# Performance work log

Hardware: AMD Instinct MI355X
Metric: run time of the kernel (lower is better)

The kernel has to match this reference:

```python
"""Hybrid bidirectional encoder block (1 layer): parallel gated token mixers + conv-gated MLP.

Input  x: (BATCH, SEQ, D_MODEL) float32.  Output: (BATCH, SEQ, D_MODEL).
Token-mixer sub-layer (sandwich RMSNorm):
  h = RMSNorm(x); z = h @ W_in  (one combined projection, columns split among
  attention q/k/v heads, short-conv u/B/C channels and the two branch gates)
  A: GQA, per-head RMS-normalised q/k, 2-D axial rotary (row = t // GRID_W,
     col = t % GRID_W), bidirectional, swept in 128-query blocks -> P_a -> D_MODEL
  B: short gated conv  B * dwconv3(C * u) -> P_b -> D_MODEL
  merge = sigmoid(g_a) * A + sigmoid(g_b) * B ; out = RMSNorm(merge @ W_out)
Channel-mixer sub-layer (sandwich RMSNorm): GLU MLP with centred depthwise
width-3 conv on the gate path before GELU.
"""
import jax, jax.numpy as jnp
from jax import lax
import numpy as np

D_MODEL = 1024
BATCH = 16
SEQ = 2048
DEPTH = 1

N_HEADS = 8
N_KV_HEADS = 2
HEAD_DIM = 128
Q_BLOCK = 128
GRID_W = 64
ROPE_THETA = 10000.0
AXIS_ROPE_DIM = HEAD_DIM // 2
D_CONV = D_MODEL
CONV_W = 3
D_FF = 2816
EPS = 1e-6
Q_W = N_HEADS * HEAD_DIM
KV_W = N_KV_HEADS * HEAD_DIM
IN_COLS = Q_W + 2 * KV_W + 3 * D_CONV + 2 * D_MODEL


def rmsnorm(x, g):
    xf = x.astype(jnp.float32)
    y = xf * lax.rsqrt(jnp.mean(xf * xf, axis=-1, keepdims=True) + EPS)
    return (y * g.astype(jnp.float32)).astype(x.dtype)


def dwconv3(x, w):
    xp = jnp.pad(x, ((0, 0), (1, 1), (0, 0)))
    return xp[:, :-2] * w[0] + xp[:, 1:-1] * w[1] + xp[:, 2:] * w[2]


def rope_tables(pos):
    half = AXIS_ROPE_DIM // 2
    freqs = ROPE_THETA ** (-jnp.arange(half, dtype=jnp.float32) / half)
    ang = pos[:, None] * freqs[None, :]
    ang = jnp.concatenate([ang, ang], axis=-1)
    return jnp.cos(ang), jnp.sin(ang)


def apply_rot(x, cos, sin):
    d = x.shape[-1] // 2
    rot = jnp.concatenate([-x[..., d:], x[..., :d]], axis=-1)
    c = cos[:, None, :].astype(x.dtype)
    s = sin[:, None, :].astype(x.dtype)
    return x * c + rot * s


def rope2d(x, tabs):
    cos_r, sin_r, cos_c, sin_c = tabs
    xr = apply_rot(x[..., :AXIS_ROPE_DIM], cos_r, sin_r)
    xc = apply_rot(x[..., AXIS_ROPE_DIM:], cos_c, sin_c)
    return jnp.concatenate([xr, xc], axis=-1)


def blocked_gqa(q, k, v):
    B, S = q.shape[0], q.shape[1]
    nblk = S // Q_BLOCK
    G = N_HEADS // N_KV_HEADS
    scale = HEAD_DIM ** -0.5
    qb = q.reshape(B, nblk, Q_BLOCK, N_KV_HEADS, G, HEAD_DIM).transpose(1, 0, 3, 4, 2, 5)
    kt = k.transpose(0, 2, 1, 3)
    vt = v.transpose(0, 2, 1, 3)

    def one_block(qblk):
        s = jnp.einsum('bkgqd,bksd->bkgqs', qblk, kt, preferred_element_type=jnp.float32) * scale
        p = jax.nn.softmax(s, axis=-1)
        return jnp.einsum('bkgqs,bksd->bkgqd', p.astype(vt.dtype), vt)

    o = lax.map(one_block, qb)
    return o.transpose(1, 0, 4, 2, 3, 5).reshape(B, S, N_HEADS * HEAD_DIM)


def mixer_sublayer(x, tabs, pre_g, w_in, gate_b, q_norm_g, k_norm_g, conv_w,
                   w_attn_proj, w_conv_proj, w_out, post_g):
    B, S, _ = x.shape
    h = rmsnorm(x, pre_g)
    z = h @ w_in
    splits = np.cumsum([Q_W, KV_W, KV_W, D_CONV, D_CONV, D_CONV, D_MODEL]).tolist()
    q, k, v, u, b_gate, c_gate, ga, gb = jnp.split(z, splits, axis=-1)
    q = rmsnorm(q.reshape(B, S, N_HEADS, HEAD_DIM), q_norm_g)
    k = rmsnorm(k.reshape(B, S, N_KV_HEADS, HEAD_DIM), k_norm_g)
    v = v.reshape(B, S, N_KV_HEADS, HEAD_DIM)
    q = rope2d(q, tabs)
    k = rope2d(k, tabs)
    y_a = blocked_gqa(q, k, v) @ w_attn_proj
    y_b = (b_gate * dwconv3(c_gate * u, conv_w)) @ w_conv_proj
    g_a = jax.nn.sigmoid(ga + gate_b[:D_MODEL])
    g_b = jax.nn.sigmoid(gb + gate_b[D_MODEL:])
    out = (g_a * y_a + g_b * y_b) @ w_out
    return rmsnorm(out, post_g)


def ffn_sublayer(x, pre_g, w_up, conv_w, w_down, post_g):
    h = rmsnorm(x, pre_g)
    up = h @ w_up
    a, b = jnp.split(up, 2, axis=-1)
    hidden = jax.nn.gelu(dwconv3(a, conv_w), approximate=True) * b
    return rmsnorm(hidden @ w_down, post_g)


def setup_inputs(seed: int = 0) -> dict:
    key = jax.random.key(seed)
    ks = jax.random.split(key, 16)
    nrm = lambda k, shape, s: jax.random.normal(k, shape, jnp.float32) * s
    gain = lambda k, n: 1.0 + nrm(k, (DEPTH, n), 0.02)
    return {
        "x": nrm(ks[0], (BATCH, SEQ, D_MODEL), 1.0),
        "mix_pre_g": gain(ks[1], D_MODEL),
        "w_in": nrm(ks[2], (DEPTH, D_MODEL, IN_COLS), D_MODEL ** -0.5),
        "gate_b": nrm(ks[3], (DEPTH, 2 * D_MODEL), 0.01),
        "q_norm_g": gain(ks[4], HEAD_DIM),
        "k_norm_g": gain(ks[5], HEAD_DIM),
        "mix_conv_w": nrm(ks[6], (DEPTH, CONV_W, D_CONV), CONV_W ** -0.5),
        "w_attn_proj": nrm(ks[7], (DEPTH, Q_W, D_MODEL), Q_W ** -0.5),
        "w_conv_proj": nrm(ks[8], (DEPTH, D_CONV, D_MODEL), D_CONV ** -0.5),
        "w_out": nrm(ks[9], (DEPTH, D_MODEL, D_MODEL), D_MODEL ** -0.5),
        "mix_post_g": gain(ks[10], D_MODEL),
        "ffn_pre_g": gain(ks[11], D_MODEL),
        "w_up": nrm(ks[12], (DEPTH, D_MODEL, 2 * D_FF), D_MODEL ** -0.5),
        "ffn_conv_w": nrm(ks[13], (DEPTH, CONV_W, D_FF), CONV_W ** -0.5),
        "w_down": nrm(ks[14], (DEPTH, D_FF, D_MODEL), D_FF ** -0.5),
        "ffn_post_g": gain(ks[15], D_MODEL),
    }


def reference(x, mix_pre_g, w_in, gate_b, q_norm_g, k_norm_g, mix_conv_w,
              w_attn_proj, w_conv_proj, w_out, mix_post_g, ffn_pre_g, w_up,
              ffn_conv_w, w_down, ffn_post_g):
    S = x.shape[1]
    ROWS = S // GRID_W
    rows, cols = jnp.meshgrid(jnp.arange(ROWS), jnp.arange(GRID_W), indexing='ij')
    row_pos = rows.reshape(-1).astype(jnp.float32)
    col_pos = cols.reshape(-1).astype(jnp.float32)
    cos_r, sin_r = rope_tables(row_pos)
    cos_c, sin_c = rope_tables(col_pos)
    tabs = (cos_r, sin_r, cos_c, sin_c)
    for l in range(DEPTH):
        x = x + mixer_sublayer(x, tabs, mix_pre_g[l], w_in[l], gate_b[l], q_norm_g[l],
                               k_norm_g[l], mix_conv_w[l], w_attn_proj[l], w_conv_proj[l],
                               w_out[l], mix_post_g[l])
        x = x + ffn_sublayer(x, ffn_pre_g[l], w_up[l], ffn_conv_w[l], w_down[l], ffn_post_g[l])
    return x
```

## Files before the change

### kernel.hip

```cpp
#include <hip/hip_runtime.h>
#include <hip/hip_cooperative_groups.h>
#include <cstdio>
#include <cstdint>
namespace cg = cooperative_groups;

constexpr int DM = 1024, NBATCH = 16, SEQ = 2048, MTOK = NBATCH * SEQ;
constexpr int NH = 8, NKV = 2, HD = 128, DFF = 2816, INC = 6656;
constexpr float RMS_EPS = 1e-6f;

namespace pg8 {
#define PG8_LAS __attribute__((address_space(3)))
typedef unsigned short bf16_t;
typedef short bf16x8 __attribute__((ext_vector_type(8)));
typedef float f32x4 __attribute__((ext_vector_type(4)));
typedef unsigned u32x4 __attribute__((ext_vector_type(4)));
constexpr int BM = 256, BK = 64, HALF = 128, HTB = HALF * BK * 2  , STAGE_BYTES = 8 * HTB, NXCD = 8, WGM = 8;

__host__ __device__ __forceinline__ int lds_byte(int r, int c) { const int st = (r >> 4) * 2 + (c >> 5), rr = r & 15, cc = c & 31, ob = rr * 64 + cc * 2; return st * 1024 + (ob ^ (((ob >> 9) & 1) << 5)); }
__host__ __device__ __forceinline__ void stage_rc(int b, int& R, int& C) { const int st = b / 1024, sb = b % 1024, swz = sb ^ (((sb >> 9) & 1) << 5); R = (st >> 1) * 16 + swz / 64; C = (st & 1) * 32 + (swz % 64) / 2; }
__host__ __device__ __forceinline__ int perm32(int rho) { const int n = rho >> 4, i = rho & 15; return 8 * (i >> 2) + 4 * n + (i & 3); }

struct Unit { int pm, pn; };
struct Gemm { const bf16_t* A; const bf16_t* Bt; int M, N, K; };

// ... 283 lines not shown
__device__ __forceinline__ void finishSM(f32x16& p0, f32x16& p1, float alpha, float& l_reg, bf16x8& pa0, bf16x8& pa1, bf16x8& pa2, bf16x8& pa3) {
  for (int r = 0; r < 16; ++r) p1[r] = __builtin_amdgcn_exp2f(p1[r]);
  float ps = 0; for (int r = 0; r < 16; ++r) ps += p0[r]; for (int r = 0; r < 16; ++r) ps += p1[r];
  { auto rr = __builtin_amdgcn_permlane32_swap(__float_as_uint(ps), __float_as_uint(ps), false, false);
    ps = __uint_as_float(rr[0]) + __uint_as_float(rr[1]); }
  l_reg = l_reg * alpha + ps;
#define PK4(P, BASE, OUT) do { unsigned a0 = cvtpk(P[BASE + 0], P[BASE + 1]), a1 = cvtpk(P[BASE + 2], P[BASE + 3]);   \
    unsigned b0 = cvtpk(P[BASE + 4], P[BASE + 5]), b1 = cvtpk(P[BASE + 6], P[BASE + 7]);                              \
    auto r0 = __builtin_amdgcn_permlane32_swap(a0, b0, false, false); auto r1 = __builtin_amdgcn_permlane32_swap(a1, b1, false, false); \
    u32x4 w = {r0[0], r1[0], r0[1], r1[1]}; OUT = *reinterpret_cast<bf16x8*>(&w); } while (0)
  PK4(p0, 0, pa0); PK4(p0, 8, pa1); PK4(p1, 0, pa2); PK4(p1, 8, pa3);
#undef PK4
}
__device__ __forceinline__ void qkt(f32x16& p0, f32x16& p1, const bf16* Ks, const bf16x8* qr, int r32, int hi) {
  p0 = f32x16{}; p1 = f32x16{};
  for (int d0 = 0; d0 < 8; ++d0) { int cb = (d0 * 16 + hi * 8) * 2;
    bf16x8 b0 = *reinterpret_cast<const bf16x8*>((const char*)Ks + KSWZ(r32, cb));
    bf16x8 b1 = *reinterpret_cast<const bf16x8*>((const char*)Ks + KSWZ(32 + r32, cb));
    p0 = __builtin_amdgcn_mfma_f32_32x32x16_bf16(b0, qr[d0], p0, 0, 0, 0);
    p1 = __builtin_amdgcn_mfma_f32_32x32x16_bf16(b1, qr[d0], p1, 0, 0, 0); }
}
__device__ __forceinline__ int v_st(int k, int c) { const int kk = (k & ~0xC) | ((k & 4) << 1) | ((k & 8) >> 1); return ((kk >> 3) * 4 + (c >> 5)) * 512 + ((kk & 7) * 32 + (c & 31)) * 2; }
__device__ __forceinline__ int v_rd_base(int lane) { return ((lane & 3) << 3) | (((lane >> 2) & 3) << 6) | (((lane >> 4) & 1) << 5) | (((lane >> 5) & 1) << 8); }
constexpr int v_rd_off(int d0, int ks, int half) { return d0 * 512 + ks * 4096 + half * 2048; }
template <int OFF> __device__ __forceinline__ s16x4 tr_read(int vb) {
  s16x4 r; asm volatile("ds_read_b64_tr_b16 %0, %1 offset:%2" : "=&v"(r) : "v"(vb), "i"(OFF) : "memory"); return r;
}
template <int D0> __device__ __forceinline__ void pv_one(f32x16& od, int vb, bf16x8 pa0, bf16x8 pa1, bf16x8 pa2, bf16x8 pa3) {
  const s16x4 l0 = tr_read<v_rd_off(D0, 0, 0)>(vb), h0 = tr_read<v_rd_off(D0, 0, 1)>(vb), l1 = tr_read<v_rd_off(D0, 1, 0)>(vb), h1 = tr_read<v_rd_off(D0, 1, 1)>(vb);
  const s16x4 l2 = tr_read<v_rd_off(D0, 2, 0)>(vb), h2 = tr_read<v_rd_off(D0, 2, 1)>(vb), l3 = tr_read<v_rd_off(D0, 3, 0)>(vb), h3 = tr_read<v_rd_off(D0, 3, 1)>(vb);
  asm volatile("s_waitcnt lgkmcnt(0)" ::: "memory"); SBAR();
#define PK(L, H) (bf16x8){L[0], L[1], L[2], L[3], H[0], H[1], H[2], H[3]}
  od = __builtin_amdgcn_mfma_f32_32x32x16_bf16(pa0, PK(l0, h0), od, 0, 0, 0);
  od = __builtin_amdgcn_mfma_f32_32x32x16_bf16(pa1, PK(l1, h1), od, 0, 0, 0);
  od = __builtin_amdgcn_mfma_f32_32x32x16_bf16(pa2, PK(l2, h2), od, 0, 0, 0);
  od = __builtin_amdgcn_mfma_f32_32x32x16_bf16(pa3, PK(l3, h3), od, 0, 0, 0);
#undef PK
}
__device__ __forceinline__ void pv_d0(f32x16* o, int vb, bf16x8 pa0, bf16x8 pa1, bf16x8 pa2, bf16x8 pa3) {
  pv_one<0>(o[0], vb, pa0, pa1, pa2, pa3); pv_one<1>(o[1], vb, pa0, pa1, pa2, pa3); pv_one<2>(o[2], vb, pa0, pa1, pa2, pa3); pv_one<3>(o[3], vb, pa0, pa1, pa2, pa3);
}

__device__ __forceinline__ void attn_unit(const bf16* Qb, const bf16* __restrict__ Kh, const bf16* __restrict__ Vh, bf16* Ob, int t0,
                                          const float* __restrict__ qg, const float* __restrict__ rope, int seq, char* lds) {
  const int tid = threadIdx.x, wid = tid >> 6, lane = tid & 63, r32 = lane & 31, hi = lane >> 5;
  bf16* V_lds = (bf16*)lds; bf16* K_lds = (bf16*)(lds + 2 * SHM_V);
  float* ws = (float*)(lds + 2 * SHM_V + 2 * SHM_K) + wid * 64; float* li_l = ws; float* al_l = ws + 32;
  float m_reg = -1e30f, l_reg = 0; f32x16 o[4] = {}; bf16x8 qr[8];
  {
    const bf16* Qw = Qb + (long)(wid * QBLK + r32) * LDQ + hi * 8;
    float qf[8][8]; float ss = 0.f;
#pragma unroll
    for (int d0 = 0; d0 < 8; ++d0) { const bf16x8 raw = ld8(Qw + d0 * 16);
#pragma unroll
      for (int j = 0; j < 8; ++j) { qf[d0][j] = __uint_as_float(((unsigned)(unsigned short)raw[j]) << 16); ss += qf[d0][j] * qf[d0][j]; } }
    { auto rr = __builtin_amdgcn_permlane32_swap(__float_as_uint(ss), __float_as_uint(ss), false, false); ss = __uint_as_float(rr[0]) + __uint_as_float(rr[1]); }
    const float rs = 1.0f / sqrtf(ss * (1.0f / 128.0f) + RMS_EPS);
#pragma unroll
    for (int d0 = 0; d0 < 8; ++d0) { const f32x4 g0 = *(const f32x4*)(qg + d0 * 16 + hi * 8), g1 = *(const f32x4*)(qg + d0 * 16 + hi * 8 + 4);
#pragma unroll
      for (int j = 0; j < 4; ++j) { qf[d0][j] *= rs * g0[j]; qf[d0][4 + j] *= rs * g1[j]; } }
    const int t = t0 + wid * QBLK + r32;
#pragma unroll
    for (int half = 0; half < 2; ++half) { const int pos = half ? (t & 63) : (t >> 6);
#pragma unroll
      for (int dd = 0; dd < 2; ++dd) { const float* tp = rope + ((size_t)pos * 32 + dd * 16 + hi * 8) * 2; const int d0 = 4 * half + dd;
#pragma unroll
        for (int j2 = 0; j2 < 4; ++j2) { const f32x4 cs = *(const f32x4*)(tp + 4 * j2);
#pragma unroll
          for (int e = 0; e < 2; ++e) { const int j = 2 * j2 + e; const float c = cs[2 * e], s = cs[2 * e + 1], a = qf[d0][j], b = qf[d0 + 2][j];
            qf[d0][j] = a * c - b * s; qf[d0 + 2][j] = b * c + a * s; } } } }
#pragma unroll
    for (int d0 = 0; d0 < 8; ++d0) { u32x4 w = {cvtpk(qf[d0][0], qf[d0][1]), cvtpk(qf[d0][2], qf[d0][3]), cvtpk(qf[d0][4], qf[d0][5]), cvtpk(qf[d0][6], qf[d0][7])}; qr[d0] = *reinterpret_cast<bf16x8*>(&w); }
  }
  const int sr = tid >> 4, sc = (tid & 15) * 8, vst0 = v_st(sr, sc), vst1 = v_st(32 + sr, sc);
  const int vb0 = (int)(uintptr_t)V_lds + v_rd_base(lane);
  struct { bf16x8 vs0, vs1, ks0, ks1; } sr_[2];
#define SLOAD(i, k0) do { sr_[i].vs0 = ld8(&Vh[(long)((k0) + sr) * LDK + sc]); sr_[i].vs1 = ld8(&Vh[(long)((k0) + 32 + sr) * LDK + sc]); \
    sr_[i].ks0 = ld8(&Kh[(long)((k0) + sr) * LDK + sc]); sr_[i].ks1 = ld8(&Kh[(long)((k0) + 32 + sr) * LDK + sc]); } while (0)
#define SWRITE(b, i) do { *(bf16x8*)((char*)V_lds + (b) * SHM_V + vst0) = sr_[i].vs0;          \
    *(bf16x8*)((char*)V_lds + (b) * SHM_V + vst1) = sr_[i].vs1; int kc = sc * 2;               \
    *(bf16x8*)((char*)K_lds + (b) * SHM_K + KSWZ(sr, kc)) = sr_[i].ks0;                       \
    *(bf16x8*)((char*)K_lds + (b) * SHM_K + KSWZ(32 + sr, kc)) = sr_[i].ks1; } while (0)
#define SWAIT() asm volatile("s_waitcnt vmcnt(4)" ::: "memory")
#define RESC(a) do { if (__any((a) < 1.f)) { if (hi == 0) al_l[r32] = (a); asm volatile("s_waitcnt lgkmcnt(0)" ::: "memory"); \
    for (int d = 0; d < 4; ++d) for (int r = 0; r < 16; ++r) o[d][r] *= al_l[crow(r, hi)]; } } while (0)
  f32x16 pA0, pA1, pB0, pB1; float mnA, mnB, alA, alB; bf16x8 pa0, pa1, pa2, pa3; const int NT = seq / KVBLK;
  constexpr int SE = 0, SO = 1;
  SLOAD(SE, 0); asm volatile("s_waitcnt vmcnt(0)" ::: "memory"); SWRITE(0, SE); __syncthreads();
  qkt(pA0, pA1, K_lds, qr, r32, hi); partialSM(pA0, pA1, m_reg, mnA, alA);
  SLOAD(SO, KVBLK); if (2 < NT) SLOAD(SE, 2 * KVBLK);
  SWAIT(); SWRITE(1, SO); __syncthreads();
  for (int j = 1; j + 1 < NT; j += 2) {
    SBAR(); qkt(pB0, pB1, (bf16*)((char*)K_lds + SHM_K), qr, r32, hi);
    finishSM(pA0, pA1, alA, l_reg, pa0, pa1, pa2, pa3); SBAR();
    SLOAD(SO, (j + 2) * KVBLK); SBAR();
    pv_d0(o, vb0, pa0, pa1, pa2, pa3); partialSM(pB0, pB1, m_reg, mnB, alB);
    __syncthreads(); SWAIT(); SWRITE(0, SE);
    RESC(alB); __syncthreads();
    SBAR(); qkt(pA0, pA1, K_lds, qr, r32, hi);
    finishSM(pB0, pB1, alB, l_reg, pa0, pa1, pa2, pa3); SBAR();
    if (j + 3 < NT) SLOAD(SE, (j + 3) * KVBLK); SBAR();
    pv_d0(o, vb0 + (int)SHM_V, pa0, pa1, pa2, pa3); partialSM(pA0, pA1, m_reg, mnA, alA);
    __syncthreads(); SWAIT(); SWRITE(1, SO);
    RESC(alA); __syncthreads();
  }
  SBAR(); qkt(pB0, pB1, (bf16*)((char*)K_lds + SHM_K), qr, r32, hi);
  finishSM(pA0, pA1, alA, l_reg, pa0, pa1, pa2, pa3); SBAR();
  pv_d0(o, vb0, pa0, pa1, pa2, pa3); partialSM(pB0, pB1, m_reg, mnB, alB);
  __syncthreads(); RESC(alB);
  finishSM(pB0, pB1, alB, l_reg, pa0, pa1, pa2, pa3); SBAR();
  pv_d0(o, vb0 + (int)SHM_V, pa0, pa1, pa2, pa3);
  if (hi == 0) li_l[r32] = l_reg; asm volatile("s_waitcnt lgkmcnt(0)" ::: "memory");
  float rli[16];
#pragma unroll
  for (int r = 0; r < 16; ++r) rli[r] = __builtin_amdgcn_rcpf(li_l[crow(r, hi)]);
  __syncthreads();
  { int sb = wid * 8192 + hi * 1024 + r32 * 2; asm volatile("" : "+v"(sb));
    char* stg = lds + sb;
#pragma unroll
    for (int r = 0; r < 16; ++r) {
#pragma unroll
      for (int d0 = 0; d0 < 4; ++d0) *(bf16*)(stg + ((r & 3) + 8 * (r >> 2)) * 256 + d0 * 64) = (bf16)(cvtpk(o[d0][r] * rli[r], 0.f) & 0xffffu); }
    asm volatile("s_waitcnt lgkmcnt(0)" ::: "memory");
    int rb = wid * 8192 + (lane >> 4) * 256 + (lane & 15) * 16; asm volatile("" : "+v"(rb));
    bf16* Ow = Ob + (long)(wid * QBLK + (lane >> 4)) * LDO + (lane & 15) * 8;
#pragma unroll
    for (int i = 0; i < 8; ++i) { const u32x4 v = *(const u32x4*)(lds + rb + i * 1024); *(u32x4*)(Ow + (long)(i * 4) * LDO) = v; } }
  __syncthreads();
#undef SLOAD
#undef SWRITE
#undef SWAIT
#undef RESC
}
#undef KSWZ
#undef SBAR
}

#define LAS __attribute__((address_space(3)))
typedef unsigned short bf16;
typedef unsigned v4u __attribute__((ext_vector_type(4)));
typedef float f32x4 __attribute__((ext_vector_type(4)));
constexpr size_t MiB = 1u << 20;
constexpr size_t WS_WIN = 0, WS_WCAT = 13 * MiB, WS_WOUT = 17 * MiB, WS_WUP = 19 * MiB, WS_WDOWN = 30 * MiB, WS_ROPE = 36 * MiB;
constexpr size_t WS_BAR = 36 * MiB + 65536;
constexpr size_t WS_XN = 40 * MiB;
constexpr size_t WS_ACAT = 104 * MiB;
constexpr size_t WS_K = 232 * MiB, WS_V = 248 * MiB;
constexpr size_t WS_U = 264 * MiB, WS_CG = 328 * MiB;
constexpr size_t WS_OUT = 264 * MiB;
constexpr size_t WS_UPA = 104 * MiB, WS_UPB = 280 * MiB;
constexpr size_t WS_DOWN = 104 * MiB;
constexpr size_t WS_END = 456 * MiB;
constexpr int LDS_BYTES = 131072 + 1024;
constexpr int NPHASE = 11;

__device__ __forceinline__ unsigned pk2(float lo, float hi) { return pg8::cvt_pk_bf16(lo, hi); }
__device__ __forceinline__ float wave_sum(float v) {
#pragma unroll
    for (int o = 1; o < 64; o <<= 1) v += __shfl_xor(v, o);
    return v;
}
__device__ __forceinline__ void p0_transpose_item(const float* W, int N, bf16* WT, int ldwt, int koff, LAS float* scr, int item, int lane) {
    const int nblk = N / 32, kb = item / nblk, nb = item % nblk, k0 = 64 * kb, n0 = 32 * nb;
#pragma unroll 8
    for (int i = 0; i < 32; ++i) { const int kk = 2 * i + (lane >> 5); scr[kk * 33 + (lane & 31)] = W[(size_t)(k0 + kk) * N + n0 + (lane & 31)]; }
    asm volatile("s_waitcnt lgkmcnt(0)" ::: "memory");
    const int c = lane & 7;
#pragma unroll
    for (int j = 0; j < 4; ++j) { const int n = (lane >> 3) + 8 * j; const LAS float* s = scr + (8 * c) * 33 + n;
        v4u o; o.x = pk2(s[0 * 33], s[1 * 33]); o.y = pk2(s[2 * 33], s[3 * 33]); o.z = pk2(s[4 * 33], s[5 * 33]); o.w = pk2(s[6 * 33], s[7 * 33]);
        *(v4u*)(WT + (size_t)(n0 + n) * ldwt + koff + k0 + 8 * c) = o; }
    asm volatile("s_waitcnt lgkmcnt(0)" ::: "memory");
}
__device__ __forceinline__ void ld8bf(const bf16* p, float (&f)[8]) { pg8::unpack8(*(const v4u*)p, f); }
__device__ __forceinline__ void st8bf(bf16* p, const float (&f)[8]) { *(v4u*)p = pg8::pack8(f); }
__device__ __forceinline__ f32x4 bf4(unsigned long long w) { const unsigned lo = (unsigned)w, hi = (unsigned)(w >> 32); return (f32x4){__uint_as_float(lo << 16), __uint_as_float(lo & 0xffff0000u), __uint_as_float(hi << 16), __uint_as_float(hi & 0xffff0000u)}; }
__device__ __forceinline__ float gelu_tanh(float v) {
    const float u = 0.7978845608028654f * (v + 0.044715f * v * v * v);
    return v * __builtin_amdgcn_rcpf(1.0f + __builtin_amdgcn_exp2f(-2.0f * 1.4426950408889634f * u));
}

#define GAS __attribute__((address_space(1)))
#define XB_TMO      128
#define XB_XCNT(j)  (256  + 64 * (j))
#define XB_XSUB(j)  (1280 + 64 * (j))
#define XB_XGEN(j)  (2304 + 64 * (j))
#define XB_TOP      3328
#define XB_TOPGEN   3392
#define XCD_BAR_WORDS 3456
#define XB_SPIN_CAP (1u << 18)

__device__ __forceinline__ unsigned xb_ld(unsigned* p)              { return __hip_atomic_load(p, __ATOMIC_RELAXED, __HIP_MEMORY_SCOPE_AGENT); }
__device__ __forceinline__ unsigned xb_add(unsigned* p, unsigned v) { return __hip_atomic_fetch_add(p, v, __ATOMIC_RELAXED, __HIP_MEMORY_SCOPE_AGENT); }
__device__ __forceinline__ unsigned xb_xcc_id() { return (unsigned)__builtin_amdgcn_s_getreg((3 << 11) | 20) & 0xFu; }
#define XB_SPIN(cond, bar) do { unsigned _sp = 0; while (cond) { __builtin_amdgcn_s_sleep(1); \
    if ((++_sp & 255u) == 0u) { if (xb_ld(&(bar)[XB_TMO])) break; if (_sp > XB_SPIN_CAP) { atomicAdd(&(bar)[XB_TMO], 1u); break; } } } } while (0)

struct XcdBarrier {
    unsigned* bar; unsigned x;
    volatile LAS unsigned* st;
};

__device__ __forceinline__ XcdBarrier xcd_barrier_post(unsigned* bar, volatile LAS unsigned* st) {
    XcdBarrier b; b.bar = bar; b.x = xb_xcc_id(); b.st = st;
    if (threadIdx.x == 0) (void)xb_add(&bar[XB_XCNT(b.x)], 1u);
    return b;
}
__device__ __forceinline__ void xcd_barrier_complete(unsigned* bar, unsigned x, unsigned& nloc, unsigned& nx) {
    const unsigned G = gridDim.x * gridDim.y * gridDim.z;
    unsigned sum, cnt, mine, sp = 0u;
    for (;;) {
        sum = 0u; cnt = 0u; mine = 0u;
#pragma unroll
        for (unsigned j = 0; j < 16; ++j) { const unsigned c = xb_ld(&bar[XB_XCNT(j)]); sum += c; cnt += (c > 0u) ? 1u : 0u; mine = (j == x) ? c : mine; }
        if (sum == G) break;
        __builtin_amdgcn_s_sleep(1);
        if ((++sp & 255u) == 0u) { if (xb_ld(&bar[XB_TMO])) break; if (sp > XB_SPIN_CAP) { atomicAdd(&bar[XB_TMO], 1u); break; } }
    }
    nloc = mine > 0u ? mine : 1u; nx = cnt > 0u ? cnt : 1u;
}

__device__ __forceinline__ void xcd_barrier(const XcdBarrier& b) {
    asm volatile("s_waitcnt vmcnt(0)" ::: "memory");
    __syncthreads();
    if (threadIdx.x == 0) {
        unsigned* bar = b.bar;
        __builtin_amdgcn_s_waitcnt(0);
        unsigned nloc = b.st[0], nx = b.st[1];
        if (nloc == 0u) { xcd_barrier_complete(bar, b.x, nloc, nx); b.st[0] = nloc; b.st[1] = nx; }
        const unsigned old = xb_add(&bar[XB_XSUB(b.x)], 1u);
        const unsigned gen = old / nloc;
        if (old + 1u == (gen + 1u) * nloc) {
            __builtin_amdgcn_fence(__ATOMIC_RELEASE, "agent");
            asm volatile("s_waitcnt vmcnt(0)" ::: "memory");
            const unsigned og = xb_add(&bar[XB_TOP], 1u);
            const unsigned tg = og / nx;
            if (og + 1u == (tg + 1u) * nx) xb_add(&bar[XB_TOPGEN], 1u);
            else XB_SPIN(xb_ld(&bar[XB_TOPGEN]) == tg, bar);
            __builtin_amdgcn_fence(__ATOMIC_ACQUIRE, "agent");
            xb_add(&bar[XB_XGEN(b.x)], 1u);
            asm volatile("s_waitcnt vmcnt(0)" ::: "memory");
        } else {
            XB_SPIN(xb_ld(&bar[XB_XGEN(b.x)]) == gen, bar);
            __builtin_amdgcn_fence(__ATOMIC_ACQUIRE, "agent");
            asm volatile("s_waitcnt vmcnt(0)" ::: "memory");
        }
    }
    __syncthreads();
}

struct Args { const float* in[16]; float* out; unsigned char* ws; int ph_lo, ph_hi; };

__global__ void __launch_bounds__(512, 2) mk_fwd(Args a) {
    extern __shared__ __attribute__((aligned(16))) unsigned char lds[];
    cg::grid_group grid = cg::this_grid();
    const int tid = threadIdx.x, lane = tid & 63, wave = __builtin_amdgcn_readfirstlane(tid >> 6);
    const int G = gridDim.x, bx = blockIdx.x;
    const int vcu = (G % 8 == 0) ? (bx % 8) * (G / 8) + bx / 8 : bx;
    const int gw = vcu * 8 + wave, NGW = G * 8;
    const int gtid = vcu * 512 + tid, NGT = G * 512;
    unsigned char* ws = a.ws;
    const float* x = a.in[0]; const float* mix_pre_g = a.in[1]; const float* w_in = a.in[2]; const float* gate_b = a.in[3];
    const float* q_norm_g = a.in[4]; const float* k_norm_g = a.in[5]; const float* mix_conv_w = a.in[6]; const float* w_attn_proj = a.in[7];
    const float* w_conv_proj = a.in[8]; const float* w_out = a.in[9]; const float* mix_post_g = a.in[10]; const float* ffn_pre_g = a.in[11];
    const float* w_up = a.in[12]; const float* ffn_conv_w = a.in[13]; const float* w_down = a.in[14]; const float* ffn_post_g = a.in[15];
    float* out = a.out;
    bf16* WinT = (bf16*)(ws + WS_WIN); bf16* WcatT = (bf16*)(ws + WS_WCAT); bf16* WoutT = (bf16*)(ws + WS_WOUT); bf16* WupT = (bf16*)(ws + WS_WUP); bf16* WdownT = (bf16*)(ws + WS_WDOWN);
    float* rope = (float*)(ws + WS_ROPE);
    bf16* XN = (bf16*)(ws + WS_XN); bf16* ACAT = (bf16*)(ws + WS_ACAT); bf16* KB = (bf16*)(ws + WS_K); bf16* VB = (bf16*)(ws + WS_V);
    bf16* UB = (bf16*)(ws + WS_U); bf16* CGB = (bf16*)(ws + WS_CG); bf16* GA = (bf16*)out; bf16* GB = (bf16*)out + (size_t)MTOK * DM;
    bf16* OUTB = (bf16*)(ws + WS_OUT); bf16* UPA = (bf16*)(ws + WS_UPA); bf16* UPB = (bf16*)(ws + WS_UPB); bf16* DOWNB = (bf16*)(ws + WS_DOWN);
    const int lo = a.ph_lo, hi = a.ph_hi;
#ifndef PHMASK
#define PHMASK 0x7ff
#endif
#define IN(k) (((PHMASK >> (k)) & 1) && lo <= (k) && (k) < hi)
#define SEAM(k) do { xcd_barrier(bar); } while (0)
    LAS unsigned char* ldsl = (LAS unsigned char*)lds;
    if (tid < 64) ((LAS unsigned*)(ldsl + 131072))[tid] = 0u;
    __syncthreads();
    unsigned* barw = (unsigned*)(ws + WS_BAR);
    if (bx == 0) for (int i = tid; i < XCD_BAR_WORDS; i += 512) barw[i] = 0u;

    if (IN(0)) {
        LAS float* scr = (LAS float*)(ldsl + wave * 16384);
        constexpr int I_IN = 16 * (INC / 32), I_SQ = 16 * 32, I_UP = 16 * (2 * DFF / 32), I_DN = (DFF / 64) * 32;
        constexpr int NITEMS = I_IN + 3 * I_SQ + I_UP + I_DN;
        for (int it = gw; it < NITEMS; it += NGW) {
            int r = it;
            if (r < I_IN) { p0_transpose_item(w_in, INC, WinT, 1024, 0, scr, r, lane); continue; } r -= I_IN;
            if (r < I_SQ) { p0_transpose_item(w_attn_proj, DM, WcatT, 2048, 0, scr, r, lane); continue; } r -= I_SQ;
            if (r < I_SQ) { p0_transpose_item(w_conv_proj, DM, WcatT, 2048, 1024, scr, r, lane); continue; } r -= I_SQ;
            if (r < I_SQ) { p0_transpose_item(w_out, DM, WoutT, 1024, 0, scr, r, lane); continue; } r -= I_SQ;
            if (r < I_UP) { p0_transpose_item(w_up, 2 * DFF, WupT, 1024, 0, scr, r, lane); continue; } r -= I_UP;
            p0_transpose_item(w_down, DM, WdownT, DFF, 0, scr, r, lane);
        }
        for (int e = gtid; e < 64 * 32; e += NGT) { const int pos = e >> 5, f = e & 31;
            const float freq = __builtin_amdgcn_exp2f(-(float)f * (13.287712379549449f / 32.0f));
            const float rev = (float)pos * freq * 0.15915494309189535f;
            rope[2 * e] = __builtin_amdgcn_cosf(rev); rope[2 * e + 1] = __builtin_amdgcn_sinf(rev); }
        f32x4 g[4];
#pragma unroll
        for (int j = 0; j < 4; ++j) g[j] = ((const f32x4*)mix_pre_g)[lane + 64 * j];
        for (int m = gw; m < MTOK; m += NGW) {
            const f32x4* xr = (const f32x4*)(x + (size_t)m * DM) + lane; f32x4 v[4]; float s = 0.f;
#pragma unroll
            for (int j = 0; j < 4; ++j) { v[j] = xr[64 * j]; s += (v[j].x * v[j].x + v[j].y * v[j].y) + (v[j].z * v[j].z + v[j].w * v[j].w); }
            const float rs = 1.0f / sqrtf(wave_sum(s) * (1.0f / DM) + RMS_EPS);
            unsigned long long* o8 = (unsigned long long*)(XN + (size_t)m * DM) + lane;
#pragma unroll
            for (int j = 0; j < 4; ++j) { const f32x4 y = v[j] * rs * g[j]; o8[64 * j] = (unsigned long long)pk2(y.x, y.y) | ((unsigned long long)pk2(y.z, y.w) << 32); }
        }
    }
    grid.sync();
    const XcdBarrier bar = xcd_barrier_post(barw, (volatile LAS unsigned*)(ldsl + 131072 + 32));
    if (IN(1)) {
        pg8::Gemm g{XN, WinT, MTOK, INC, DM}; pg8::StaticOrder S; S.init(MTOK, INC, G, bx);
        pg8::EpiIn E{ACAT, KB, VB, UB, CGB, GA, GB, gate_b};
        pg8::gemm_phase<pg8::EpiIn, pg8::StaticOrder, true, true>(ldsl, g, S, E);
    }
    SEAM(1);
    if (IN(2)) {
        for (int it = gw; it < MTOK * NKV; it += NGW) { const int row = it >> 1, h = it & 1, t = row & (SEQ - 1);
            const int blk = lane >> 5, i = lane & 31, ca = blk * 64 + i, cb = ca + 32;
            bf16* kp = KB + (size_t)row * 256 + h * 128;
            float va = __uint_as_float((unsigned)kp[ca] << 16), vb = __uint_as_float((unsigned)kp[cb] << 16);
            const float rs = 1.0f / sqrtf(wave_sum(va * va + vb * vb) * (1.0f / 128.0f) + RMS_EPS);
            va *= rs * k_norm_g[ca]; vb *= rs * k_norm_g[cb];
            const int pos = blk ? (t & 63) : (t >> 6); const float c = rope[(pos * 32 + i) * 2], s = rope[(pos * 32 + i) * 2 + 1];
            const unsigned ra = pk2(va * c - vb * s, 0.f), rb = pk2(vb * c + va * s, 0.f);
            kp[ca] = (bf16)(ra & 0xffffu); kp[cb] = (bf16)(rb & 0xffffu); }
        for (int it = gtid; it < (MTOK / 32) * 128; it += NGT) { const int cc = it & 127, rc = it >> 7, c0 = cc * 8, r0 = rc * 32;
            float w0[8], w1[8], w2[8];
#pragma unroll
            for (int j = 0; j < 8; ++j) { w0[j] = mix_conv_w[c0 + j]; w1[j] = mix_conv_w[DM + c0 + j]; w2[j] = mix_conv_w[2 * DM + c0 + j]; }
            float prev[8], cur[8], nxt[8], t1[8], t2[8];
            if ((r0 & (SEQ - 1)) == 0) {
#pragma unroll
                for (int j = 0; j < 8; ++j) prev[j] = 0.f; }
            else { ld8bf(UB + (size_t)(r0 - 1) * DM + c0, t1); ld8bf(CGB + (size_t)(r0 - 1) * DM + c0, t2);
#pragma unroll
                for (int j = 0; j < 8; ++j) prev[j] = t1[j] * t2[j]; }
            ld8bf(UB + (size_t)r0 * DM + c0, t1); ld8bf(CGB + (size_t)r0 * DM + c0, t2);
#pragma unroll
            for (int j = 0; j < 8; ++j) cur[j] = t1[j] * t2[j];
#pragma unroll 4
            for (int r = 0; r < 32; ++r) { const int row = r0 + r;
                if (((row + 1) & (SEQ - 1)) == 0) {
#pragma unroll
                    for (int j = 0; j < 8; ++j) nxt[j] = 0.f; }
                else { ld8bf(UB + (size_t)(row + 1) * DM + c0, t1); ld8bf(CGB + (size_t)(row + 1) * DM + c0, t2);
#pragma unroll
                    for (int j = 0; j < 8; ++j) nxt[j] = t1[j] * t2[j]; }
                float bg[8], o8[8]; bf16* bp = ACAT + (size_t)row * 2048 + 1024 + c0; ld8bf(bp, bg);
#pragma unroll
                for (int j = 0; j < 8; ++j) { o8[j] = bg[j] * (w0[j] * prev[j] + w1[j] * cur[j] + w2[j] * nxt[j]); prev[j] = cur[j]; cur[j] = nxt[j]; }
                st8bf(bp, o8); }
        }
    }
    SEAM(2);
    if (IN(3)) {
        int seq_rt = SEQ; asm volatile("" : "+s"(seq_rt));
        for (int i = 0;; ++i) { const int L = i * G + bx; if (L >= NBATCH * NH * (SEQ / 256)) break;
            int grp, s; if (G == 256) { grp = i * 8 + (bx & 7); s = bx >> 3; } else { grp = L >> 5; s = L & 31; }
            const int b = grp >> 1, kvh = grp & 1, h = kvh * 4 + (s >> 3), qb = s & 7;
            const size_t row0 = (size_t)b * SEQ + qb * 256;
            attn::attn_unit(ACAT + row0 * 2048 + h * 128, KB + (size_t)b * SEQ * 256 + kvh * 128, VB + (size_t)b * SEQ * 256 + kvh * 128,
                            ACAT + row0 * 2048 + h * 128, qb * 256, q_norm_g, rope, seq_rt, (char*)lds); }
    }
    SEAM(3);
    if (IN(4)) {
        pg8::Gemm g{ACAT, WcatT, MTOK, DM, 2048}; pg8::StaticOrder S; S.init(MTOK, DM, G, bx);
        pg8::EpiMerge E{GA, GB, XN};
        pg8::gemm_phase<pg8::EpiMerge, pg8::StaticOrder, true, true>(ldsl, g, S, E);
    }
    SEAM(4);
    if (IN(5)) {
        pg8::Gemm g{XN, WoutT, MTOK, DM, DM}; pg8::StaticOrder S; S.init(MTOK, DM, G, bx);
        pg8::EpiBf E{OUTB, DM};
        pg8::gemm_phase<pg8::EpiBf, pg8::StaticOrder, true, true>(ldsl, g, S, E);
    }
    SEAM(5);
    if (IN(6)) {
        f32x4 g1[4], g2[4];
#pragma unroll
        for (int j = 0; j < 4; ++j) { g1[j] = ((const f32x4*)mix_post_g)[lane + 64 * j]; g2[j] = ((const f32x4*)ffn_pre_g)[lane + 64 * j]; }
        for (int m = gw; m < MTOK; m += NGW) {
            const unsigned long long* orow = (const unsigned long long*)(OUTB + (size_t)m * DM) + lane; const f32x4* xr = (const f32x4*)(x + (size_t)m * DM) + lane; f32x4 v[4], xv[4]; float s = 0.f;
#pragma unroll
            for (int j = 0; j < 4; ++j) { v[j] = bf4(orow[64 * j]); xv[j] = xr[64 * j]; s += (v[j].x * v[j].x + v[j].y * v[j].y) + (v[j].z * v[j].z + v[j].w * v[j].w); }
            const float rs = 1.0f / sqrtf(wave_sum(s) * (1.0f / DM) + RMS_EPS); float s2 = 0.f;
            f32x4* o4 = (f32x4*)(out + (size_t)m * DM) + lane;
#pragma unroll
            for (int j = 0; j < 4; ++j) { v[j] = xv[j] + v[j] * rs * g1[j]; o4[64 * j] = v[j]; s2 += (v[j].x * v[j].x + v[j].y * v[j].y) + (v[j].z * v[j].z + v[j].w * v[j].w); }
            const float rs2 = 1.0f / sqrtf(wave_sum(s2) * (1.0f / DM) + RMS_EPS);
            unsigned long long* o8 = (unsigned long long*)(XN + (size_t)m * DM) + lane;
#pragma unroll
            for (int j = 0; j < 4; ++j) { const f32x4 y = v[j] * rs2 * g2[j]; o8[64 * j] = (unsigned long long)pk2(y.x, y.y) | ((unsigned long long)pk2(y.z, y.w) << 32); }
        }
    }
    SEAM(6);
    if (IN(7)) {
        pg8::Gemm g{XN, WupT, MTOK, 2 * DFF, DM}; pg8::StaticOrder S; S.init(MTOK, 2 * DFF, G, bx);
        pg8::EpiUp E{UPA, UPB};
        pg8::gemm_phase<pg8::EpiUp, pg8::StaticOrder, true, true>(ldsl, g, S, E);
    }
    SEAM(7);
    if (IN(8)) {
        constexpr int NCC = DFF / 8;
        for (int it = gtid; it < (MTOK / 32) * NCC; it += NGT) { const int cc = it % NCC, rc = it / NCC, c0 = cc * 8, r0 = rc * 32;
            float w0[8], w1[8], w2[8];
#pragma unroll
            for (int j = 0; j < 8; ++j) { w0[j] = ffn_conv_w[c0 + j]; w1[j] = ffn_conv_w[DFF + c0 + j]; w2[j] = ffn_conv_w[2 * DFF + c0 + j]; }
            float prev[8], cur[8], nxt[8];
            if ((r0 & (SEQ - 1)) == 0) {
#pragma unroll
                for (int j = 0; j < 8; ++j) prev[j] = 0.f; }
            else ld8bf(UPA + (size_t)(r0 - 1) * DFF + c0, prev);
            ld8bf(UPA + (size_t)r0 * DFF + c0, cur);
#pragma unroll 4
            for (int r = 0; r < 32; ++r) { const int row = r0 + r;
                if (((row + 1) & (SEQ - 1)) == 0) {
#pragma unroll
                    for (int j = 0; j < 8; ++j) nxt[j] = 0.f; }
                else ld8bf(UPA + (size_t)(row + 1) * DFF + c0, nxt);
                float bg[8], o8[8]; bf16* bp = UPB + (size_t)row * DFF + c0; ld8bf(bp, bg);
#pragma unroll
                for (int j = 0; j < 8; ++j) { o8[j] = gelu_tanh(w0[j] * prev[j] + w1[j] * cur[j] + w2[j] * nxt[j]) * bg[j]; prev[j] = cur[j]; cur[j] = nxt[j]; }
                st8bf(bp, o8); }
        }
    }
    SEAM(8);
    if (IN(9)) {
        pg8::Gemm g{UPB, WdownT, MTOK, DM, DFF}; pg8::StaticOrder S; S.init(MTOK, DM, G, bx);
        pg8::EpiBf E{DOWNB, DM};
        pg8::gemm_phase<pg8::EpiBf, pg8::StaticOrder, true, true>(ldsl, g, S, E);
    }
    SEAM(9);
    if (IN(10)) {
        f32x4 g1[4];
#pragma unroll
        for (int j = 0; j < 4; ++j) g1[j] = ((const f32x4*)ffn_post_g)[lane + 64 * j];
        for (int m = gw; m < MTOK; m += NGW) {
            const unsigned long long* drow = (const unsigned long long*)(DOWNB + (size_t)m * DM) + lane; f32x4* o4 = (f32x4*)(out + (size_t)m * DM) + lane; f32x4 v[4], xv[4]; float s = 0.f;
#pragma unroll
            for (int j = 0; j < 4; ++j) { v[j] = bf4(drow[64 * j]); xv[j] = o4[64 * j]; s += (v[j].x * v[j].x + v[j].y * v[j].y) + (v[j].z * v[j].z + v[j].w * v[j].w); }
            const float rs = 1.0f / sqrtf(wave_sum(s) * (1.0f / DM) + RMS_EPS);
#pragma unroll
            for (int j = 0; j < 4; ++j) o4[64 * j] = xv[j] + v[j] * rs * g1[j];
        }
    }
#undef IN
#undef SEAM
}

extern "C" void kernel_launch(void* const* d_in, const int* in_sizes, int n_in, void* d_out, int out_size, void* d_ws, size_t ws_size, hipStream_t stream) {
    static int grid = 0;
    if (grid == 0) {
        if (n_in != 16 || in_sizes[0] != MTOK * DM || out_size != MTOK * DM || ws_size < WS_END) {
            fprintf(stderr, "kernel_launch: unexpected shapes: n_in %d in0 %d out %d ws %zu (need >= %zu)\n", n_in, n_in > 0 ? in_sizes[0] : -1, out_size, ws_size, (size_t)WS_END); grid = -1; return; }
        int dev = 0, cus = 0, per_cu = 0;
        if (hipGetDevice(&dev) != hipSuccess || hipDeviceGetAttribute(&cus, hipDeviceAttributeMultiprocessorCount, dev) != hipSuccess) { grid = -1; return; }
        if (hipFuncSetAttribute((const void*)mk_fwd, hipFuncAttributeMaxDynamicSharedMemorySize, LDS_BYTES) != hipSuccess) { fprintf(stderr, "kernel_launch: hipFuncSetAttribute failed\n"); grid = -1; return; }
        if (hipOccupancyMaxActiveBlocksPerMultiprocessor(&per_cu, (const void*)mk_fwd, 512, LDS_BYTES) != hipSuccess || per_cu < 1) { fprintf(stderr, "kernel_launch: occupancy query gave %d\n", per_cu); per_cu = 1; }
        (void)hipGetLastError();
        grid = cus * per_cu;
        fprintf(stderr, "kernel_launch: grid %d (cus %d x %d)\n", grid, cus, per_cu);
    }
    if (grid < 0) return;
    Args a{};
    for (int i = 0; i < 16; ++i) a.in[i] = (const float*)d_in[i];
    a.out = (float*)d_out; a.ws = (unsigned char*)d_ws; a.ph_lo = 0; a.ph_hi = NPHASE;
    void* args[] = {&a};
    const hipError_t e = hipLaunchCooperativeKernel((const void*)mk_fwd, dim3(grid), dim3(512), args, LDS_BYTES, stream);
    if (e != hipSuccess) fprintf(stderr, "kernel_launch: cooperative launch failed: %s (grid %d)\n", hipGetErrorString(e), grid);
}
```

Before: 1.813 ms.

## Vectorize weight transpose, K-norm/rope pass, and replace initial grid sync

The weight transpose now handles 64x64 tiles, loading float4 vectors from global memory, with a wider LDS pitch. The K RMSNorm plus rotary pass now processes 8 channels per lane with 128-bit loads and stores and a shuffle-based rotation, in place of scalar bf16 accesses. The input RMSNorm loop handles two rows per wave iteration to increase memory-level parallelism. Barrier memory is now cleared by a host memset before launch, so the grid.sync after phase 0 becomes the cheaper XCD barrier seam; this adds an extra memset call per launch and enlarges LDS per block.

```diff
diff --git a/kernel.hip b/kernel.hip
--- a/kernel.hip
+++ b/kernel.hip
@@ -459,7 +459,7 @@
 constexpr size_t WS_UPA = 104 * MiB, WS_UPB = 280 * MiB;
 constexpr size_t WS_DOWN = 104 * MiB;
 constexpr size_t WS_END = 456 * MiB;
-constexpr int LDS_BYTES = 131072 + 1024;
+constexpr int LDS_BYTES = 131072 + 8192, LDS_CTL = 131072 + 4096;
 constexpr int NPHASE = 11;
 
 __device__ __forceinline__ unsigned pk2(float lo, float hi) { return pg8::cvt_pk_bf16(lo, hi); }
@@ -469,14 +469,17 @@
     return v;
 }
 __device__ __forceinline__ void p0_transpose_item(const float* W, int N, bf16* WT, int ldwt, int koff, LAS float* scr, int item, int lane) {
-    const int nblk = N / 32, kb = item / nblk, nb = item % nblk, k0 = 64 * kb, n0 = 32 * nb;
-#pragma unroll 8
-    for (int i = 0; i < 32; ++i) { const int kk = 2 * i + (lane >> 5); scr[kk * 33 + (lane & 31)] = W[(size_t)(k0 + kk) * N + n0 + (lane & 31)]; }
+    const int nblk = N / 64, kb = item / nblk, nb = item % nblk, k0 = 64 * kb, n0 = 64 * nb;
+    f32x4 v[16];
+#pragma unroll
+    for (int i = 0; i < 16; ++i) v[i] = *(const f32x4*)(W + (size_t)(k0 + i * 4 + (lane >> 4)) * N + n0 + (lane & 15) * 4);
+#pragma unroll
+    for (int i = 0; i < 16; ++i) { LAS float* d = scr + (i * 4 + (lane >> 4)) * 65 + (lane & 15) * 4; d[0] = v[i].x; d[1] = v[i].y; d[2] = v[i].z; d[3] = v[i].w; }
     asm volatile("s_waitcnt lgkmcnt(0)" ::: "memory");
     const int c = lane & 7;
 #pragma unroll
-    for (int j = 0; j < 4; ++j) { const int n = (lane >> 3) + 8 * j; const LAS float* s = scr + (8 * c) * 33 + n;
-        v4u o; o.x = pk2(s[0 * 33], s[1 * 33]); o.y = pk2(s[2 * 33], s[3 * 33]); o.z = pk2(s[4 * 33], s[5 * 33]); o.w = pk2(s[6 * 33], s[7 * 33]);
+    for (int j = 0; j < 8; ++j) { const int n = (lane >> 3) + 8 * j; const LAS float* s = scr + (8 * c) * 65 + n;
+        v4u o; o.x = pk2(s[0 * 65], s[1 * 65]); o.y = pk2(s[2 * 65], s[3 * 65]); o.z = pk2(s[4 * 65], s[5 * 65]); o.w = pk2(s[6 * 65], s[7 * 65]);
         *(v4u*)(WT + (size_t)(n0 + n) * ldwt + koff + k0 + 8 * c) = o; }
     asm volatile("s_waitcnt lgkmcnt(0)" ::: "memory");
 }
@@ -585,14 +588,15 @@
 #define IN(k) (((PHMASK >> (k)) & 1) && lo <= (k) && (k) < hi)
 #define SEAM(k) do { xcd_barrier(bar); } while (0)
     LAS unsigned char* ldsl = (LAS unsigned char*)lds;
-    if (tid < 64) ((LAS unsigned*)(ldsl + 131072))[tid] = 0u;
+    if (tid < 64) ((LAS unsigned*)(ldsl + LDS_CTL))[tid] = 0u;
     __syncthreads();
     unsigned* barw = (unsigned*)(ws + WS_BAR);
-    if (bx == 0) for (int i = tid; i < XCD_BAR_WORDS; i += 512) barw[i] = 0u;
+    const XcdBarrier bar = xcd_barrier_post(barw, (volatile LAS unsigned*)(ldsl + LDS_CTL + 32));
+    if (a.ph_hi < 0) grid.sync();
 
     if (IN(0)) {
-        LAS float* scr = (LAS float*)(ldsl + wave * 16384);
-        constexpr int I_IN = 16 * (INC / 32), I_SQ = 16 * 32, I_UP = 16 * (2 * DFF / 32), I_DN = (DFF / 64) * 32;
+        LAS float* scr = (LAS float*)(ldsl + wave * 16640);
+        constexpr int I_IN = 16 * (INC / 64), I_SQ = 16 * 16, I_UP = 16 * (2 * DFF / 64), I_DN = (DFF / 64) * 16;
         constexpr int NITEMS = I_IN + 3 * I_SQ + I_UP + I_DN;
         for (int it = gw; it < NITEMS; it += NGW) {
             int r = it;
@@ -610,18 +614,23 @@
         f32x4 g[4];
 #pragma unroll
         for (int j = 0; j < 4; ++j) g[j] = ((const f32x4*)mix_pre_g)[lane + 64 * j];
-        for (int m = gw; m < MTOK; m += NGW) {
-            const f32x4* xr = (const f32x4*)(x + (size_t)m * DM) + lane; f32x4 v[4]; float s = 0.f;
-#pragma unroll
-            for (int j = 0; j < 4; ++j) { v[j] = xr[64 * j]; s += (v[j].x * v[j].x + v[j].y * v[j].y) + (v[j].z * v[j].z + v[j].w * v[j].w); }
-            const float rs = 1.0f / sqrtf(wave_sum(s) * (1.0f / DM) + RMS_EPS);
+        for (int m = gw; m < MTOK; m += 2 * NGW) {
+            const int m2 = m + NGW; const bool has2 = m2 < MTOK;
+            const f32x4* xr = (const f32x4*)(x + (size_t)m * DM) + lane; const f32x4* xr2 = (const f32x4*)(x + (size_t)(has2 ? m2 : m) * DM) + lane; f32x4 v[4], u[4]; float s = 0.f, s2 = 0.f;
+#pragma unroll
+            for (int j = 0; j < 4; ++j) { v[j] = xr[64 * j]; u[j] = xr2[64 * j]; }
+#pragma unroll
+            for (int j = 0; j < 4; ++j) { s += (v[j].x * v[j].x + v[j].y * v[j].y) + (v[j].z * v[j].z + v[j].w * v[j].w); s2 += (u[j].x * u[j].x + u[j].y * u[j].y) + (u[j].z * u[j].z + u[j].w * u[j].w); }
+            const float rs = 1.0f / sqrtf(wave_sum(s) * (1.0f / DM) + RMS_EPS), rs2 = 1.0f / sqrtf(wave_sum(s2) * (1.0f / DM) + RMS_EPS);
             unsigned long long* o8 = (unsigned long long*)(XN + (size_t)m * DM) + lane;
 #pragma unroll
             for (int j = 0; j < 4; ++j) { const f32x4 y = v[j] * rs * g[j]; o8[64 * j] = (unsigned long long)pk2(y.x, y.y) | ((unsigned long long)pk2(y.z, y.w) << 32); }
+            if (has2) { unsigned long long* p8 = (unsigned long long*)(XN + (size_t)m2 * DM) + lane;
+#pragma unroll
+                for (int j = 0; j < 4; ++j) { const f32x4 y = u[j] * rs2 * g[j]; p8[64 * j] = (unsigned long long)pk2(y.x, y.y) | ((unsigned long long)pk2(y.z, y.w) << 32); } }
         }
     }
-    grid.sync();
-    const XcdBarrier bar = xcd_barrier_post(barw, (volatile LAS unsigned*)(ldsl + 131072 + 32));
+    SEAM(0);
     if (IN(1)) {
         pg8::Gemm g{XN, WinT, MTOK, INC, DM}; pg8::StaticOrder S; S.init(MTOK, INC, G, bx);
         pg8::EpiIn E{ACAT, KB, VB, UB, CGB, GA, GB, gate_b};
@@ -629,15 +638,23 @@
     }
     SEAM(1);
     if (IN(2)) {
-        for (int it = gw; it < MTOK * NKV; it += NGW) { const int row = it >> 1, h = it & 1, t = row & (SEQ - 1);
-            const int blk = lane >> 5, i = lane & 31, ca = blk * 64 + i, cb = ca + 32;
-            bf16* kp = KB + (size_t)row * 256 + h * 128;
-            float va = __uint_as_float((unsigned)kp[ca] << 16), vb = __uint_as_float((unsigned)kp[cb] << 16);
-            const float rs = 1.0f / sqrtf(wave_sum(va * va + vb * vb) * (1.0f / 128.0f) + RMS_EPS);
-            va *= rs * k_norm_g[ca]; vb *= rs * k_norm_g[cb];
-            const int pos = blk ? (t & 63) : (t >> 6); const float c = rope[(pos * 32 + i) * 2], s = rope[(pos * 32 + i) * 2 + 1];
-            const unsigned ra = pk2(va * c - vb * s, 0.f), rb = pk2(vb * c + va * s, 0.f);
-            kp[ca] = (bf16)(ra & 0xffffu); kp[cb] = (bf16)(rb & 0xffffu); }
+        { const int l32 = lane & 31, l16 = lane & 15; float kg[8];
+#pragma unroll
+          for (int j = 0; j < 8; ++j) kg[j] = k_norm_g[l16 * 8 + j];
+          for (int it = gw; it < MTOK / 2; it += NGW) { const int row = it * 2 + (lane >> 5), t = row & (SEQ - 1);
+            bf16* kp = KB + (size_t)row * 256 + l32 * 8; float v[8]; ld8bf(kp, v);
+            const int pos = (l16 & 8) ? (t & 63) : (t >> 6); const float* tp = rope + ((size_t)pos * 32 + (l16 & 3) * 8) * 2;
+            f32x4 cs[4];
+#pragma unroll
+            for (int q = 0; q < 4; ++q) cs[q] = *(const f32x4*)(tp + 4 * q);
+            float ss = 0.f;
+#pragma unroll
+            for (int j = 0; j < 8; ++j) ss += v[j] * v[j];
+            ss += __shfl_xor(ss, 1); ss += __shfl_xor(ss, 2); ss += __shfl_xor(ss, 4); ss += __shfl_xor(ss, 8);
+            const float rs = 1.0f / sqrtf(ss * (1.0f / 128.0f) + RMS_EPS); const float sg = (l16 & 4) ? 1.0f : -1.0f; float o8[8];
+#pragma unroll
+            for (int j = 0; j < 8; ++j) { v[j] *= rs * kg[j]; const float p = __shfl_xor(v[j], 4); const float c = cs[j >> 1][2 * (j & 1)], s = cs[j >> 1][2 * (j & 1) + 1]; o8[j] = v[j] * c + sg * p * s; }
+            st8bf(kp, o8); } }
         for (int it = gtid; it < (MTOK / 32) * 128; it += NGT) { const int cc = it & 127, rc = it >> 7, c0 = cc * 8, r0 = rc * 32;
             float w0[8], w1[8], w2[8];
 #pragma unroll
@@ -776,6 +793,7 @@
         fprintf(stderr, "kernel_launch: grid %d (cus %d x %d)\n", grid, cus, per_cu);
     }
     if (grid < 0) return;
+    if (hipMemsetAsync((char*)d_ws + WS_BAR, 0, XCD_BAR_WORDS * 4, stream) != hipSuccess) { fprintf(stderr, "kernel_launch: memset failed\n"); return; }
     Args a{};
     for (int i = 0; i < 16; ++i) a.in[i] = (const float*)d_in[i];
     a.out = (float*)d_out; a.ws = (unsigned char*)d_ws; a.ph_lo = 0; a.ph_hi = NPHASE;
```

New measurement: 1.787 ms. About the same (-1.4%).
